# Kernel optimization log

Hardware: AMD Instinct MI355X
Metric: run time of the kernel (lower is better)

## Reference

```python
import jax, jax.numpy as jnp
from jax import lax
import numpy as np

D_MODEL = 1024
BATCH = 16
SEQ = 256
DEPTH = 4
DEC_BATCH = 4
DEC_SEQ = 1024
PAST_LEN = 256

GRID_W = 64
N_MIXERS = 3
N_MLA = (DEPTH + 2) // N_MIXERS
N_CONV = (DEPTH + 1) // N_MIXERS
N_SSD = DEPTH // N_MIXERS

MLA_HEADS = 16
QK_NOPE = 64
QK_ROPE = 32
QK_DIM = QK_NOPE + QK_ROPE
V_HEAD = 64
Q_LORA = 384
KV_LORA = 256
ROPE_AXIS = QK_ROPE // 2
ROPE_BASE = 10000.0
Q_BLOCK = 128

CONV_WIDTH = 31

SSD_INNER = 2 * D_MODEL
SSD_HEADDIM = 64
SSD_HEADS = SSD_INNER // SSD_HEADDIM
SSD_GROUPS = 4
SSD_STATE = 128
SSD_CONV = 5
SSD_CONV_DIM = SSD_INNER + 2 * SSD_GROUPS * SSD_STATE
SSD_IN_DIM = SSD_INNER + SSD_CONV_DIM + 2 * SSD_HEADS
CHUNK = 128

FFN_HIDDEN = ((8 * D_MODEL + 3 * 256 - 1) // (3 * 256)) * 256
EPS = 1e-6


def rmsnorm(x, g):
    x32 = x.astype(jnp.float32)
    y = x32 * lax.rsqrt(jnp.mean(x32 * x32, axis=-1, keepdims=True) + EPS)
    return (y * g.astype(jnp.float32)).astype(x.dtype)


def layernorm(x, g, b):
    x32 = x.astype(jnp.float32)
    xc = x32 - jnp.mean(x32, axis=-1, keepdims=True)
    y = xc * lax.rsqrt(jnp.mean(xc * xc, axis=-1, keepdims=True) + EPS)
    return (y * g.astype(jnp.float32) + b.astype(jnp.float32)).astype(x.dtype)


def adaln(cond, w, b):
    return jnp.split(jax.nn.silu(cond) @ w + b, 6, axis=-1)


def modulate(h, shift, scale):
    return h * (1 + scale) + shift


def swiglu(h, w_in, w_out):
    a, u = jnp.split(h @ w_in, 2, axis=-1)
    return (jax.nn.silu(a) * u) @ w_out


def axial_angles(n_tok):
    rows = n_tok // GRID_W
    row = jnp.repeat(jnp.arange(rows, dtype=jnp.float32), GRID_W)
    col = jnp.tile(jnp.arange(GRID_W, dtype=jnp.float32), rows)
    inv = ROPE_BASE ** (-jnp.arange(0, ROPE_AXIS, 2, dtype=jnp.float32) / ROPE_AXIS)
    return row[:, None] * inv, col[:, None] * inv


def rotate_half(x, ang):
    m = ang.shape[-1]
    cos = jnp.cos(ang)[:, None, :].astype(x.dtype)
    sin = jnp.sin(ang)[:, None, :].astype(x.dtype)
    x1, x2 = x[..., :m], x[..., m:]
    return jnp.concatenate([x1 * cos - x2 * sin, x2 * cos + x1 * sin], axis=-1)


def axial_rope(x, ang_r, ang_c):
    pe = x[..., QK_NOPE:]
    return jnp.concatenate([x[..., :QK_NOPE], rotate_half(pe[..., :ROPE_AXIS], ang_r),
                            rotate_half(pe[..., ROPE_AXIS:], ang_c)], axis=-1)


def attention(q, k, v):
    b, tq, h, dk = q.shape
    scale = dk ** -0.5
    qb = q.reshape(b, tq // Q_BLOCK, Q_BLOCK, h, dk).transpose(1, 0, 2, 3, 4)

    def block(qi):
        s = jnp.einsum('bqhd,bkhd->bhqk', qi, k).astype(jnp.float32) * scale
        p = jax.nn.softmax(s, axis=-1).astype(v.dtype)
        return jnp.einsum('bhqk,bkhd->bqhd', p, v)

    o = lax.map(block, qb)
    return o.transpose(1, 0, 2, 3, 4).reshape(b, tq, h, v.shape[-1])


def mla_queries(h, w_dq, g_q, w_uq, g_qn):
    b, t, _ = h.shape
    q = (rmsnorm(h @ w_dq, g_q) @ w_uq).reshape(b, t, MLA_HEADS, QK_DIM)
    return rmsnorm(q, g_qn)


def mla_kv_latent(h, w_dkv, g_kv):
    kv = h @ w_dkv
    return rmsnorm(kv[..., :KV_LORA], g_kv), kv[..., KV_LORA:]


def mla_keys_values(ckv, kpe, w_ukv, g_kn):
    b, s, _ = ckv.shape
    kv = (ckv @ w_ukv).reshape(b, s, MLA_HEADS, QK_NOPE + V_HEAD)
    k_pe = jnp.broadcast_to(kpe[:, :, None, :], (b, s, MLA_HEADS, QK_ROPE))
    k = jnp.concatenate([kv[..., :QK_NOPE], k_pe], axis=-1)
    return rmsnorm(k, g_kn), kv[..., QK_NOPE:]


def mla_output(q, k, v, w_o):
    b, t = q.shape[:2]
    return attention(q, k, v).reshape(b, t, MLA_HEADS * V_HEAD) @ w_o


def mla_context(h, w_dq, g_q, w_uq, w_dkv, g_kv, w_ukv, g_qn, g_kn, w_o):
    q = mla_queries(h, w_dq, g_q, w_uq, g_qn)
    ckv, kpe = mla_kv_latent(h, w_dkv, g_kv)
    k, v = mla_keys_values(ckv, kpe, w_ukv, g_kn)
    return mla_output(q, k, v, w_o), ckv, kpe


def mla_latent(h, ckv_ctx, kpe_ctx, ang_r, ang_c, w_dq, g_q, w_uq, w_dkv, g_kv, w_ukv, g_qn, g_kn, w_o):
    q = axial_rope(mla_queries(h, w_dq, g_q, w_uq, g_qn), ang_r, ang_c)
    ckv, kpe = mla_kv_latent(h, w_dkv, g_kv)
    k_l, v_l = mla_keys_values(ckv, kpe, w_ukv, g_kn)
    k_l = axial_rope(k_l, ang_r, ang_c)
    k_c, v_c = mla_keys_values(ckv_ctx, kpe_ctx, w_ukv, g_kn)
    k = jnp.concatenate([k_c, k_l], axis=1)
    v = jnp.concatenate([v_c, v_l], axis=1)
    return mla_output(q, k, v, w_o)


def depthwise_conv(x, w, b):
    pad = (w.shape[0] - 1) // 2
    y = lax.conv_general_dilated(x, w[:, None, :], window_strides=(1,), padding=[(pad, pad)],
                                 dimension_numbers=('NWC', 'WIO', 'NWC'),
                                 feature_group_count=x.shape[-1])
    return y + b


def conv_module(h, w_pw1, b_pw1, w_dw, b_dw, g_ln, b_ln, w_pw2, b_pw2):
    a, g = jnp.split(h @ w_pw1 + b_pw1, 2, axis=-1)
    u = a * jax.nn.sigmoid(g)
    u = jax.nn.silu(layernorm(depthwise_conv(u, w_dw, b_dw), g_ln, b_ln))
    return u @ w_pw2 + b_pw2


def ssd_scan(x, dt, a, bm, cm, d_skip, h0):
    f32 = jnp.float32
    b, L, H, P = x.shape
    G, N = bm.shape[-2:]
    R = H // G
    nc = L // CHUNK
    xr = x.astype(f32).reshape(b, nc, CHUNK, G, R, P)
    dtr = dt.reshape(b, nc, CHUNK, G, R)
    br = bm.astype(f32).reshape(b, nc, CHUNK, G, N)
    cr = cm.astype(f32).reshape(b, nc, CHUNK, G, N)
    a_cum = jnp.cumsum(dtr * a.reshape(G, R), axis=2)
    xdt = xr * dtr[..., None]
    ac = jnp.moveaxis(a_cum, 2, -1)
    seg = ac[..., :, None] - ac[..., None, :]
    lower = jnp.tril(jnp.ones((CHUNK, CHUNK), dtype=bool))
    lmat = jnp.exp(jnp.where(lower, seg, -jnp.inf))
    cb = jnp.einsum('bcign,bcjgn->bcgij', cr, br)
    y_diag = jnp.einsum('bcgrij,bcjgrp->bcigrp', cb[:, :, :, None] * lmat, xdt)
    decay_in = jnp.exp(a_cum[:, :, -1:] - a_cum)
    states = jnp.einsum('bcjgn,bcjgrp->bcgrpn', br, xdt * decay_in[..., None])
    chunk_decay = jnp.exp(a_cum[:, :, -1])

    def step(hc, inp):
        st, dec = inp
        return hc * dec[..., None, None] + st, hc

    h_fin, h_prev = lax.scan(step, h0.astype(f32).reshape(b, G, R, P, N),
                             (jnp.moveaxis(states, 1, 0), jnp.moveaxis(chunk_decay, 1, 0)))
    h_prev = jnp.moveaxis(h_prev, 0, 1)
    y_off = jnp.einsum('bcign,bcgrpn->bcigrp', cr, h_prev) * jnp.exp(a_cum)[..., None]
    y = y_diag + y_off + xr * d_skip.astype(f32).reshape(G, R)[..., None]
    return y.reshape(b, L, H, P).astype(x.dtype), h_fin.reshape(b, H, P, N).astype(x.dtype)


def ssd_mixer(h, h0, w_in, w_conv, b_conv, dt_bias, a_log, d_skip, g_norm, w_out):
    b, t, _ = h.shape
    zxbcdt = h @ w_in
    z = zxbcdt[..., :SSD_INNER]
    xbc = jax.nn.silu(depthwise_conv(zxbcdt[..., SSD_INNER:SSD_INNER + SSD_CONV_DIM], w_conv, b_conv))
    dt_raw = zxbcdt[..., SSD_INNER + SSD_CONV_DIM:].reshape(b, t, 2, SSD_HEADS).astype(jnp.float32)
    gn = SSD_GROUPS * SSD_STATE
    x = xbc[..., :SSD_INNER].reshape(b, t, SSD_HEADS, SSD_HEADDIM)
    bm = xbc[..., SSD_INNER:SSD_INNER + gn].reshape(b, t, SSD_GROUPS, SSD_STATE)
    cm = xbc[..., SSD_INNER + gn:].reshape(b, t, SSD_GROUPS, SSD_STATE)
    dt = jax.nn.softplus(dt_raw + dt_bias.astype(jnp.float32))
    a = -jnp.exp(a_log.astype(jnp.float32))
    flip = lambda u: jnp.flip(u, axis=1)
    y_f, s_f = ssd_scan(x, dt[:, :, 0], a[0], bm, cm, d_skip[0], h0[:, 0])
    y_b, s_b = ssd_scan(flip(x), flip(dt[:, :, 1]), a[1], flip(bm), flip(cm), d_skip[1], h0[:, 1])
    y = (y_f + flip(y_b)).reshape(b, t, SSD_INNER)
    yz = (y * jax.nn.silu(z)).reshape(b, t, SSD_GROUPS, SSD_INNER // SSD_GROUPS)
    y = rmsnorm(yz, g_norm.reshape(SSD_GROUPS, SSD_INNER // SSD_GROUPS)).reshape(b, t, SSD_INNER)
    return y @ w_out, jnp.stack([s_f, s_b], axis=1)


def setup_inputs(seed: int = 0) -> dict:
    key = jax.random.key(seed)
    ks = iter(jax.random.split(key, 48))
    f32 = jnp.float32
    D = D_MODEL

    def nrm(shape, scale=1.0):
        return jax.random.normal(next(ks), shape, f32) * scale

    def gain(shape):
        return 1.0 + nrm(shape, 0.05)

    dt0 = jnp.exp(jax.random.uniform(next(ks), (N_SSD, 2, SSD_HEADS), f32,
                                     minval=np.log(0.001), maxval=np.log(0.1)))
    return {
        'x_prompt': nrm((BATCH, SEQ, D)),
        'x_sample': nrm((DEC_BATCH, DEC_SEQ, D)),
        'cache_ckv': nrm((DEC_BATCH, N_MLA, PAST_LEN, KV_LORA)),
        'cache_kpe': nrm((DEC_BATCH, N_MLA, PAST_LEN, QK_ROPE)),
        'state_ssm': nrm((DEC_BATCH, N_SSD, 2, SSD_HEADS, SSD_HEADDIM, SSD_STATE), 0.1),
        'c': nrm((DEC_BATCH, D)),
        'c_ctx': nrm((D,)),
        'w_ada': nrm((DEPTH, D, 6 * D), 0.5 * D ** -0.5),
        'b_ada': nrm((DEPTH, 6 * D), 0.02),
        'g_norm1': gain((DEPTH, D)),
        'g_norm2': gain((DEPTH, D)),
        'mla_w_dq': nrm((N_MLA, D, Q_LORA), D ** -0.5),
        'mla_g_q': gain((N_MLA, Q_LORA)),
        'mla_w_uq': nrm((N_MLA, Q_LORA, MLA_HEADS * QK_DIM), Q_LORA ** -0.5),
        'mla_w_dkv': nrm((N_MLA, D, KV_LORA + QK_ROPE), D ** -0.5),
        'mla_g_kv': gain((N_MLA, KV_LORA)),
        'mla_w_ukv': nrm((N_MLA, KV_LORA, MLA_HEADS * (QK_NOPE + V_HEAD)), KV_LORA ** -0.5),
        'mla_g_qn': gain((N_MLA, QK_DIM)),
        'mla_g_kn': gain((N_MLA, QK_DIM)),
        'mla_w_o': nrm((N_MLA, MLA_HEADS * V_HEAD, D), (MLA_HEADS * V_HEAD) ** -0.5),
        'cv_w_pw1': nrm((N_CONV, D, 2 * D), D ** -0.5),
        'cv_b_pw1': nrm((N_CONV, 2 * D), 0.02),
        'cv_w_dw': nrm((N_CONV, CONV_WIDTH, D), CONV_WIDTH ** -0.5),
        'cv_b_dw': nrm((N_CONV, D), 0.02),
        'cv_g_ln': gain((N_CONV, D)),
# ... rest of the reference not shown
```

## Files before the change

kernel.hip:

```cpp
#include <hip/hip_runtime.h>
#include <cstdint>
#include <cstdio>

constexpr int DM = 1024, T = 8192, TP = 4096;
constexpr int NCTX = 1024;
constexpr int QL = 384, KVL = 256, ROPE = 32, NOPE = 64, QKD = 96, VH = 64, NH = 16;
constexpr int FFH = 2816;
constexpr int SSI = 2048, SSH = 32, SSP = 64, SSN = 128, SSG = 4, SSCD = 3072, SSIN = 5184;
constexpr float EPS = 1e-6f;
constexpr size_t OUT_YP = 0, OUT_CKV = 8388608, OUT_KPE = 10485760, OUT_SSM = 10747904;

__device__ __forceinline__ int cond_of_row(int r) { return r < TP ? 0 : 1 + ((r - TP) >> 10); }
__device__ __forceinline__ void row_pos(int r, int& t, int& L) { if (r < TP) { t = r & 255; L = 256; } else { t = (r - TP) & 1023; L = 1024; } }
__device__ __forceinline__ float softplus_f(float x) { return fmaxf(x, 0.f) + log1pf(expf(-fabsf(x))); }

__device__ __forceinline__ float rope_inv(int i) { return i == 0 ? 1.f : i == 1 ? 0.31622776601683794f : i == 2 ? 0.1f : i == 3 ? 0.031622776601683794f : i == 4 ? 0.01f : i == 5 ? 0.0031622776601683794f : i == 6 ? 0.001f : 0.00031622776601683794f; }

__device__ __forceinline__ int olane() { int l; asm volatile("v_mbcnt_lo_u32_b32 %0, -1, 0\n\tv_mbcnt_hi_u32_b32 %0, -1, %0" : "=v"(l)); return l; }
__device__ __forceinline__ int obid() { int b = blockIdx.x; asm volatile("" : "+s"(b)); return b; }
namespace pg8 {
#define PG8_LAS __attribute__((address_space(3)))
typedef unsigned short bf16_t;
typedef short bf16x8 __attribute__((ext_vector_type(8)));
typedef float f32x4 __attribute__((ext_vector_type(4)));
// ... 1 lines not shown
constexpr int BM = 256, BK = 64, HALF = 128, HTB = HALF * BK * 2  , STAGE_BYTES = 8 * HTB, NXCD = 8, WGM = 8;

__host__ __device__ __forceinline__ int lds_byte(int r, int c) { const int st = (r >> 4) * 2 + (c >> 5), rr = r & 15, cc = c & 31, ob = rr * 64 + cc * 2; return st * 1024 + (ob ^ (((ob >> 9) & 1) << 5)); }
__host__ __device__ __forceinline__ void stage_rc(int b, int& R, int& C) { const int st = b / 1024, sb = b % 1024, swz = sb ^ (((sb >> 9) & 1) << 5); R = (st >> 1) * 16 + swz / 64; C = (st & 1) * 32 + (swz % 64) / 2; }
__host__ __device__ __forceinline__ int perm32(int rho) { const int n = rho >> 4, i = rho & 15; return 8 * (i >> 2) + 4 * n + (i & 3); }

struct Unit { int pm, pn; };
struct Gemm { const bf16_t* A; const bf16_t* Bt; int M, N, K; };

struct StaticOrder {
    int nM, nN, nwg, G, c;
    __host__ __device__ void init(int M, int N, int G_, int c_) { nM = M / BM; nN = N / BM; nwg = nM * nN; G = G_; c = c_; }
    __host__ __device__ bool next(int i, Unit& u) const {
        const long L = (long)i * G + c; if (L >= nwg) return false;
        int wgid = (int)L; { const int q = nwg / NXCD, r = nwg % NXCD, xcd = wgid % NXCD, off = wgid / NXCD; wgid = (xcd < r ? xcd * (q + 1) : r * (q + 1) + (xcd - r) * q) + off; }
        const int nig = WGM * nN, gid = wgid / nig, fm = gid * WGM, gsz = (nM - fm) < WGM ? (nM - fm) : WGM;
        u.pm = fm + ((wgid % nig) % gsz); u.pn = (wgid % nig) / gsz; return true;
    }
    __device__ __forceinline__ void a_ready(const Unit&) const {}
    __device__ __forceinline__ void done(const Unit&) const {}
};
__device__ __forceinline__ unsigned cvt_pk_bf16(float lo, float hi) { unsigned r; asm volatile("v_cvt_pk_bf16_f32 %0, %1, %2" : "=v"(r) : "v"(lo), "v"(hi)); return r; }
typedef unsigned u32x2 __attribute__((ext_vector_type(2)));
__device__ __forceinline__ void st16(void* p, u32x4 v) { *(u32x4*)p = v; }
__device__ __forceinline__ void st16f(void* p, f32x4 v) { *(f32x4*)p = v; }
__device__ __forceinline__ void st8(void* p, u32x2 v) { *(u32x2*)p = v; }
__device__ __forceinline__ float fast_sigmoid(float x) { return __builtin_amdgcn_rcpf(1.f + __builtin_amdgcn_exp2f(-1.4426950408889634f * x)); }

constexpr int SW_LD = 5632;
__device__ __forceinline__ int cond_of_pm(int pm) { return pm < 16 ? 0 : 1 + ((pm - 16) >> 2); }
template <int NBJ> struct EpiF32 {
    static constexpr bool PERM = false, AFTER_DRAIN = false;
    float* C; int ldc; const float* rstat; const float* sw;
    __device__ __forceinline__ void operator()(const f32x4 (&acc)[2][2][4][2], const Unit& u, int wr_, int wc_, int fr_, int fq_) const {
        const int t_ = olane(), wr = wr_, wc = wc_, fr = t_ & 15, fq = t_ >> 4; (void)fr_; (void)fq_;
        const int row0 = u.pm * BM + wr * 64 + fr, col0 = u.pn * (HALF * NBJ) + wc * 32 + 4 * fq;
#pragma unroll
        for (int ai = 0; ai < 2; ++ai)
#pragma unroll
            for (int m = 0; m < 4; ++m) { float* rowp = C + (size_t)(row0 + ai * HALF + m * 16) * ldc + col0;
                const float rs = rstat ? rsqrtf(rstat[row0 + ai * HALF + m * 16] * (1.f / 1024) + 1e-6f) : 1.f; const float* swp = sw ? sw + (size_t)cond_of_pm(u.pm) * SW_LD + col0 : nullptr;
#pragma unroll
                for (int bj = 0; bj < NBJ; ++bj)
#pragma unroll
                    for (int n = 0; n < 2; ++n) { f32x4 v = acc[ai][bj][m][n] * rs; if (swp) v += *(const f32x4*)(swp + bj * HALF + n * 16); st16f(rowp + bj * HALF + n * 16, v); } }
    }
};
struct EpiBf16P {
    static constexpr bool PERM = true, AFTER_DRAIN = false;
    bf16_t* O; int ldc;
    __device__ __forceinline__ void operator()(const f32x4 (&acc)[2][2][4][2], const Unit& u, int wr_, int wc_, int fr_, int fq_) const {
        const int t_ = olane(), wr = wr_, wc = wc_, fr = t_ & 15, fq = t_ >> 4; (void)fr_; (void)fq_;
        const int row0 = u.pm * BM + wr * 64 + fr, col0 = u.pn * BM + wc * 32 + 8 * fq;
#pragma unroll
        for (int ai = 0; ai < 2; ++ai)
#pragma unroll
            for (int m = 0; m < 4; ++m) { bf16_t* rowp = O + (size_t)(row0 + ai * HALF + m * 16) * ldc + col0;
#pragma unroll
                for (int bj = 0; bj < 2; ++bj) { const f32x4 v0 = acc[ai][bj][m][0], v1 = acc[ai][bj][m][1]; u32x4 w;
                    w.x = cvt_pk_bf16(v0[0], v0[1]); w.y = cvt_pk_bf16(v0[2], v0[3]); w.z = cvt_pk_bf16(v1[0], v1[1]); w.w = cvt_pk_bf16(v1[2], v1[3]);
                    st16(rowp + bj * HALF, w); } }
    }
};
struct EpiSsdIn {
    static constexpr bool PERM = true, AFTER_DRAIN = false;
    bf16_t* Z; bf16_t* XP; float* DT; const float* rstat; const float* sw;
    __device__ __forceinline__ void operator()(const f32x4 (&acc)[2][2][4][2], const Unit& u, int wr_, int wc_, int fr_, int fq_) const {
        const int t_ = olane(), wr = wr_, wc = wc_, fr = t_ & 15, fq = t_ >> 4; (void)fr_; (void)fq_;
        const int row0 = u.pm * BM + wr * 64 + fr;
        const float* swp = sw + (size_t)cond_of_pm(u.pm) * SW_LD + u.pn * BM + wc * 32 + 8 * fq;
        if (u.pn < 20) {
            bf16_t* base = u.pn < 8 ? Z : XP; const int ld = u.pn < 8 ? 2048 : 3072, colt = (u.pn < 8 ? u.pn : u.pn - 8) * BM, col0 = colt + wc * 32 + 8 * fq;
#pragma unroll
            for (int ai = 0; ai < 2; ++ai)
#pragma unroll
                for (int m = 0; m < 4; ++m) { bf16_t* rowp = base + (size_t)(row0 + ai * HALF + m * 16) * ld + col0;
                    const float rs = rsqrtf(rstat[row0 + ai * HALF + m * 16] * (1.f / 1024) + 1e-6f);
#pragma unroll
                    for (int bj = 0; bj < 2; ++bj) { const f32x4 v0 = acc[ai][bj][m][0] * rs + *(const f32x4*)(swp + bj * HALF), v1 = acc[ai][bj][m][1] * rs + *(const f32x4*)(swp + bj * HALF + 4); u32x4 w;
                        w.x = cvt_pk_bf16(v0[0], v0[1]); w.y = cvt_pk_bf16(v0[2], v0[3]); w.z = cvt_pk_bf16(v1[0], v1[1]); w.w = cvt_pk_bf16(v1[2], v1[3]);
                        st16(rowp + bj * HALF, w); } }
        } else if (wc < 2) {
#pragma unroll
            for (int ai = 0; ai < 2; ++ai)
#pragma unroll
                for (int m = 0; m < 4; ++m) { float* rp = DT + (size_t)(row0 + ai * HALF + m * 16) * 64 + wc * 32 + 8 * fq;
                    const float rs = rsqrtf(rstat[row0 + ai * HALF + m * 16] * (1.f / 1024) + 1e-6f);
                    st16f(rp, acc[ai][0][m][0] * rs + *(const f32x4*)swp); st16f(rp + 4, acc[ai][0][m][1] * rs + *(const f32x4*)(swp + 4)); }
        }
    }
};
template <int MODE> struct EpiGlu {
    static constexpr bool PERM = false, AFTER_DRAIN = false;
    bf16_t* O; int ldo; const float* bias; int H; const float* rstat; const float* sw;
    __device__ __forceinline__ void operator()(const f32x4 (&acc)[2][2][4][2], const Unit& u, int wr_, int wc_, int fr_, int fq_) const {
        const int t_ = olane(), wr = wr_, wc = wc_, fr = t_ & 15, fq = t_ >> 4; (void)fr_; (void)fq_;
        const int row0 = u.pm * BM + wr * 64 + fr;
#pragma unroll
        for (int bj = 0; bj < 2; ++bj) {
            const int f0 = 16 * (8 * u.pn + 4 * bj + wc) + 4 * fq;
            f32x4 ba = (f32x4){0.f, 0.f, 0.f, 0.f}, bu = ba;
            if (MODE == 1) { ba = *(const f32x4*)(bias + f0); bu = *(const f32x4*)(bias + H + f0); }
            { const float* swp = sw + (size_t)cond_of_pm(u.pm) * SW_LD + u.pn * BM + bj * HALF + wc * 32 + 4 * fq; ba += *(const f32x4*)swp; bu += *(const f32x4*)(swp + 16); }
#pragma unroll
            for (int ai = 0; ai < 2; ++ai)
#pragma unroll
                for (int m = 0; m < 4; ++m) { const float rs = rsqrtf(rstat[row0 + ai * HALF + m * 16] * (1.f / 1024) + 1e-6f);
                    const f32x4 a = acc[ai][bj][m][0] * rs + ba, g = acc[ai][bj][m][1] * rs + bu; float o[4];
#pragma unroll
                    for (int j = 0; j < 4; ++j) o[j] = MODE == 0 ? a[j] * fast_sigmoid(a[j]) * g[j] : a[j] * fast_sigmoid(g[j]);
                    u32x2 w; w.x = cvt_pk_bf16(o[0], o[1]); w.y = cvt_pk_bf16(o[2], o[3]);
                    st8(O + (size_t)(row0 + ai * HALF + m * 16) * ldo + f0, w); }
        }
    }
};
template <int NBJ> struct EpiResid {
    static constexpr bool PERM = false, AFTER_DRAIN = false;
    const float* xlo; const float* xhi; float* xout; const float* mods_l; int g_off; const float* bias;
    bf16_t* XG; const float* GT; float* stat;
    __device__ __forceinline__ void operator()(const f32x4 (&acc)[2][2][4][2], const Unit& u, int wr_, int wc_, int fr_, int fq_) const {
        const int t_ = olane(), wr = wr_, wc = wc_, fr = t_ & 15, fq = t_ >> 4; (void)fr_; (void)fq_;
        const int cond = u.pm < 16 ? 0 : 1 + ((u.pm - 16) >> 2);
        const float* gate = mods_l + (size_t)cond * 6144 + g_off; const float* xin = u.pm < 16 ? xlo : xhi;
        const int row0 = u.pm * BM + wr * 64 + fr, col0 = u.pn * (HALF * NBJ) + wc * 32 + 4 * fq;
        float ss[2][4];
#pragma unroll
        for (int ai = 0; ai < 2; ++ai)
#pragma unroll
            for (int m = 0; m < 4; ++m) ss[ai][m] = 0.f;
        const float* gt = XG ? GT + (size_t)cond * 1024 : nullptr;
#pragma unroll
        for (int bj = 0; bj < NBJ; ++bj)
#pragma unroll
            for (int n = 0; n < 2; ++n) { const int c = col0 + bj * HALF + n * 16; const f32x4 g4 = *(const f32x4*)(gate + c);
                const f32x4 b4 = bias ? *(const f32x4*)(bias + c) : (f32x4){0.f, 0.f, 0.f, 0.f};
                f32x4 G4 = (f32x4){0.f, 0.f, 0.f, 0.f}; if (XG) G4 = *(const f32x4*)(gt + c);
#pragma unroll
                for (int ai = 0; ai < 2; ++ai)
#pragma unroll
                    for (int m = 0; m < 4; ++m) { const size_t off = (size_t)(row0 + ai * HALF + m * 16) * 1024 + c;
                        const f32x4 xo = *(const f32x4*)(xin + off); const f32x4 xn = xo + g4 * (acc[ai][bj][m][n] + b4); st16f(xout + off, xn);
                        if (XG) { const f32x4 xg = xn * G4; u32x2 w; w.x = cvt_pk_bf16(xg[0], xg[1]); w.y = cvt_pk_bf16(xg[2], xg[3]); st8(XG + off, w);
                            ss[ai][m] += (xn[0] * xn[0] + xn[1] * xn[1]) + (xn[2] * xn[2] + xn[3] * xn[3]); } } }
        if (XG) {
#pragma unroll
            for (int ai = 0; ai < 2; ++ai)
#pragma unroll
                for (int m = 0; m < 4; ++m) { float s = ss[ai][m];
                    s += __builtin_bit_cast(float, __builtin_amdgcn_ds_bpermute((t_ ^ 16) << 2, __builtin_bit_cast(int, s)));
                    s += __builtin_bit_cast(float, __builtin_amdgcn_ds_bpermute((t_ ^ 32) << 2, __builtin_bit_cast(int, s)));
                    if (fq == 0) atomicAdd(stat + row0 + ai * HALF + m * 16, s); }
        }
    }
};
template <class Epi, class Sched, bool ALIGN_EPI = false, bool SP2 = false, bool HALFN = false>
__device__ __forceinline__ void gemm_phase(PG8_LAS unsigned char* lds, const Gemm g, const Sched& S, const Epi& E, const int wave_in) {
    const int tid = wave_in * 64 + olane(), wid = __builtin_amdgcn_readfirstlane(tid >> 6), lane = tid & 63, wr = wid >> 2, wc = wid & 3, fr = lane & 15, fq = lane >> 4;
    const int K = g.K, nt = K / BK;
    unsigned voffA[2], voffB[2];
#pragma unroll
    for (int i = 0; i < 2; ++i) { int R, C; stage_rc(tid * 16 + i * 8192, R, C); const int Rb = Epi::PERM ? ((R & ~31) + perm32(R & 31)) : R;
        voffA[i] = (unsigned)(R * K + C) * 2u; voffB[i] = (unsigned)(Rb * K + C) * 2u; }
    const size_t kstep = (size_t)(BK * 2);
    const size_t hstep = (size_t)HALF * K * 2;
// ... 668 lines not shown
#pragma unroll
    for (int bs = 0; bs < 4; ++bs) {
        const a_bf16x8 v0 = (a_bf16x8){vl0[bs][0], vl0[bs][1], vl0[bs][2], vl0[bs][3], vh0[bs][0], vh0[bs][1], vh0[bs][2], vh0[bs][3]}, v1 = (a_bf16x8){vl1[bs][0], vl1[bs][1], vl1[bs][2], vl1[bs][3], vh1[bs][0], vh1[bs][1], vh1[bs][2], vh1[bs][3]};
        const a_bf16x8 pb = __builtin_bit_cast(a_bf16x8, pw[bs]);
        o0 = __builtin_amdgcn_mfma_f32_32x32x16_bf16(v0, pb, o0, 0, 0, 0); o1 = __builtin_amdgcn_mfma_f32_32x32x16_bf16(v1, pb, o1, 0, 0, 0); }
}
__device__ __forceinline__ void ph_attn(Frame& F, const bf16* Q, const bf16* K, const bf16* KV, bf16* AO) {
    const int lane = F.lane, r32 = lane & 31, hi = lane >> 5, wave = F.wave, tid = F.tid;
    LAS unsigned char* lds = F.lds;
    const int kr_a = tid / 12, kp_a = tid % 12, kr_b = (tid + 512) / 12, kp_b = (tid + 512) % 12, vr = tid >> 3, vp = tid & 7;
    const bool has_b = tid < 256;
    for (int uu = F.vcu; uu < 512; uu += F.G) {
        int head, q0, NT, kbase_ctx, kbase_lat;
        if (uu < 256) { const int seq = uu >> 4; head = uu & 15; q0 = seq * 256; NT = 4; kbase_ctx = seq * 256; kbase_lat = 0; }
        else { const int u2 = uu - 256, b = u2 >> 6, qb = u2 & 3; head = (u2 >> 2) & 15; q0 = TP + b * 1024 + qb * 256; NT = 20; kbase_ctx = T + b * 256; kbase_lat = TP + b * 1024; }
        a_bf16x8 qf[6];
        { const bf16* qp = Q + ((size_t)(q0 + wave * 32 + r32) * 16 + head) * 96 + hi * 8;
#pragma unroll
          for (int s = 0; s < 6; ++s) qf[s] = *(const GAS a_bf16x8*)(qp + 16 * s); }
        a_f32x16 o0, o1;
#pragma unroll
        for (int r = 0; r < 16; ++r) { o0[r] = 0.f; o1[r] = 0.f; }
        float m = -INFINITY, l = 0.f;
        v4u ka0, kb0, vv0, ka1, kb1, vv1;
#define AT_LOAD(t, KA, KB2, VV) do { const int kr0_ = (t) < 4 ? kbase_ctx + 64 * (t) : kbase_lat + 64 * ((t) - 4); \
            KA = *(const GAS v4u*)(K + ((size_t)(kr0_ + kr_a) * 16 + head) * 96 + kp_a * 8); \
            if (has_b) KB2 = *(const GAS v4u*)(K + ((size_t)(kr0_ + kr_b) * 16 + head) * 96 + kp_b * 8); \
            VV = *(const GAS v4u*)(KV + (size_t)(kr0_ + vr) * 2048 + head * 128 + 64 + vp * 8); } while (0)
#define AT_STORE(buf, KA, KB2, VV) do { *(LAS v4u*)(lds + (buf) * AT_KB + kr_a * AT_KS + kp_a * 16) = KA; \
            if (has_b) *(LAS v4u*)(lds + (buf) * AT_KB + kr_b * AT_KS + kp_b * 16) = KB2; \
            *(LAS v4u*)(lds + AT_VOFF + (buf) * AT_VB + vr * AT_VS + vp * 16) = VV; } while (0)
        AT_LOAD(0, ka0, kb0, vv0); AT_LOAD(1, ka1, kb1, vv1);
        AT_STORE(0, ka0, kb0, vv0);
        LDS_BARRIER();

#pragma unroll 1
        for (int t = 0; t < NT; t += 2) {
            if (t + 2 < NT) AT_LOAD(t + 2, ka0, kb0, vv0);
            at_tile(F, lds, 0, lane, qf, o0, o1, m, l);
            AT_STORE(1, ka1, kb1, vv1);
            LDS_BARRIER();
            if (t + 3 < NT) AT_LOAD(t + 3, ka1, kb1, vv1);
            at_tile(F, lds, 1, lane, qf, o0, o1, m, l);
            if (t + 2 < NT) AT_STORE(0, ka0, kb0, vv0);
            LDS_BARRIER();
        }
#undef AT_LOAD
#undef AT_STORE
        l += shx(l, lane, 32);
        const float il = 1.f / l;
        bf16* op = AO + (size_t)(q0 + wave * 32 + r32) * 1024 + head * 64 + 4 * hi;
#pragma unroll
        for (int g4 = 0; g4 < 4; ++g4) {
            v2u w0; w0.x = a_cvtpk(o0[4 * g4] * il, o0[4 * g4 + 1] * il); w0.y = a_cvtpk(o0[4 * g4 + 2] * il, o0[4 * g4 + 3] * il); *(GAS v2u*)(op + 8 * g4) = w0;
            v2u w1; w1.x = a_cvtpk(o1[4 * g4] * il, o1[4 * g4 + 1] * il); w1.y = a_cvtpk(o1[4 * g4 + 2] * il, o1[4 * g4 + 3] * il); *(GAS v2u*)(op + 32 + 8 * g4) = w1; }

    }
}
constexpr int SC_ST = 272, SC_XS = 144;
constexpr int SC_C = 0, SC_B = 128 * SC_ST, SC_M = 2 * 128 * SC_ST, SC_H = 3 * 128 * SC_ST, SC_X = SC_H + 64 * SC_ST, SC_XW = SC_X + 128 * SC_XS, SC_ARR = SC_XW + 128 * SC_XS;
static_assert(SC_ARR + 4 * 128 * 4 + 16 <= PTAB_OFF_C, "scan LDS map");
__device__ __forceinline__ int a_crow(int r, int hi) { return (r & 3) + 8 * (r >> 2) + 4 * hi; }
__device__ __forceinline__ void ph_scan(Frame& F, const bf16* xbc, const float* dt, const float* acg, const float* dsk, const float* st0, bf16* y, float* out) {
    const int lane = F.lane, r32 = lane & 31, hi = lane >> 5, wave = F.wave, tid = F.tid;
    LAS unsigned char* lds = F.lds;
    LAS float* acum = (LAS float*)(lds + SC_ARR); LAS float* wj = acum + 128; LAS float* ei = acum + 256; LAS float* dtj = acum + 384; LAS float* misc = acum + 512;
    const int q4 = (lane & 15) >> 2, gg = (lane >> 4) & 1, p4 = lane & 3;
    const int ib = wave >> 1, pb = wave & 1, nb = wave >> 1;
    for (int slot = F.vcu; slot < 256; slot += F.G) {
        const int nitem = slot < 128 ? 1 : 4;
#pragma unroll 1
        for (int ii = 0; ii < nitem; ++ii) {
            int seq, hd;
            if (slot < 128) { seq = 16 + (slot >> 5); hd = slot & 31; } else { const int pi = 4 * (slot - 128) + ii; seq = pi >> 5; hd = pi & 31; }
            const int g = hd >> 3, r0 = seq < 16 ? seq * 256 : TP + (seq - 16) * 1024, nc = seq < 16 ? 2 : 8;
#pragma unroll 1
            for (int dir = 0; dir < 2; ++dir) {
                const float dd = dsk[dir * 32 + hd];
                a_f32x16 hacc;
                if (seq < 16) {
#pragma unroll
                    for (int r = 0; r < 16; ++r) hacc[r] = 0.f;
                } else { const float* s0 = st0 + ((((size_t)(seq - 16) * 2 + dir) * 32 + hd) * 64 + 32 * pb + r32) * 128 + 32 * nb + 4 * hi;
#pragma unroll
                    for (int g4 = 0; g4 < 4; ++g4) { const v4f t4 = *(const GAS v4f*)(s0 + 8 * g4); hacc[4 * g4] = t4.x; hacc[4 * g4 + 1] = t4.y; hacc[4 * g4 + 2] = t4.z; hacc[4 * g4 + 3] = t4.w; } }
#pragma unroll
                for (int g4 = 0; g4 < 4; ++g4) { v2u w; w.x = a_cvtpk(hacc[4 * g4], hacc[4 * g4 + 1]); w.y = a_cvtpk(hacc[4 * g4 + 2], hacc[4 * g4 + 3]);
                    *(LAS v2u*)(lds + SC_H + (32 * pb + r32) * SC_ST + (32 * nb + 8 * g4 + 4 * hi) * 2) = w; }
                v4u cr[4], br[4], xr[2];
#define SC_GLOAD(c_) do { const int row0_ = r0 + (c_) * 128; \
                    _Pragma("unroll") for (int k = 0; k < 4; ++k) { const int q = tid + 512 * k, rr = q >> 4, pp = q & 15; \
                        cr[k] = *(const GAS v4u*)(xbc + (size_t)(row0_ + rr) * 3072 + 2560 + g * 128 + pp * 8); br[k] = *(const GAS v4u*)(xbc + (size_t)(row0_ + rr) * 3072 + 2048 + g * 128 + pp * 8); } \
                    _Pragma("unroll") for (int k = 0; k < 2; ++k) { const int q = tid + 512 * k, rr = q >> 3, pp = q & 7; xr[k] = *(const GAS v4u*)(xbc + (size_t)(row0_ + rr) * 3072 + hd * 64 + pp * 8); } } while (0)
                SC_GLOAD(dir == 0 ? 0 : nc - 1);
#pragma unroll 1
                for (int cc = 0; cc < nc; ++cc) {
                    const int c = dir == 0 ? cc : nc - 1 - cc, row0 = r0 + c * 128;
                    const int e = dir * 32 + hd;
                    const float last = acg[(size_t)(row0 + (dir == 0 ? 127 : 0)) * 64 + e];
                    LDS_BARRIER();
                    if (tid < 128) { const float ac = acg[(size_t)(row0 + tid) * 64 + e], dv = dt[(size_t)(row0 + tid) * 64 + e];
                        acum[tid] = ac; dtj[tid] = dv; ei[tid] = __expf(ac); if (tid == 0) misc[0] = __expf(last); }
#pragma unroll
                    for (int k = 0; k < 4; ++k) { const int q = tid + 512 * k, rr = q >> 4, pp = q & 15; *(LAS v4u*)(lds + SC_C + rr * SC_ST + pp * 16) = cr[k]; *(LAS v4u*)(lds + SC_B + rr * SC_ST + pp * 16) = br[k]; }
#pragma unroll
                    for (int k = 0; k < 2; ++k) { const int q = tid + 512 * k, rr = q >> 3, pp = q & 7; *(LAS v4u*)(lds + SC_X + rr * SC_XS + pp * 16) = xr[k];
                        const float w = dt[(size_t)(row0 + rr) * 64 + e] * __expf(last - acg[(size_t)(row0 + rr) * 64 + e]);
                        v4u s; s.x = a_cvtpk(bflo(xr[k].x) * w, bfhi(xr[k].x) * w); s.y = a_cvtpk(bflo(xr[k].y) * w, bfhi(xr[k].y) * w); s.z = a_cvtpk(bflo(xr[k].z) * w, bfhi(xr[k].z) * w); s.w = a_cvtpk(bflo(xr[k].w) * w, bfhi(xr[k].w) * w);
                        *(LAS v4u*)(lds + SC_XW + rr * SC_XS + pp * 16) = s; }
                    if (cc + 1 < nc) SC_GLOAD(dir == 0 ? cc + 1 : nc - 2 - cc);
                    LDS_BARRIER();
#pragma unroll 1
                    for (int tt = 0; tt < 2; ++tt) {
                        int lt = tt == 0 ? wave : (wave < 2 ? 8 + wave : 10 + (wave - 2));
                        const int ta = lt == 0 ? 0 : lt == 1 ? 0 : lt == 2 ? 0 : lt == 3 ? 0 : lt == 4 ? 1 : lt == 5 ? 1 : lt == 6 ? 1 : lt == 7 ? 2 : lt == 8 ? 2 : lt == 9 ? 3 : lt == 10 ? 1 : lt == 11 ? 2 : lt == 12 ? 2 : lt == 13 ? 3 : lt == 14 ? 3 : 3;
                        const int tb = lt == 0 ? 0 : lt == 1 ? 1 : lt == 2 ? 2 : lt == 3 ? 3 : lt == 4 ? 1 : lt == 5 ? 2 : lt == 6 ? 3 : lt == 7 ? 2 : lt == 8 ? 3 : lt == 9 ? 3 : lt == 10 ? 0 : lt == 11 ? 0 : lt == 12 ? 1 : lt == 13 ? 0 : lt == 14 ? 1 : 2;
                        const int jb = dir == 0 ? ta : tb, ibg = dir == 0 ? tb : ta;
                        const bool dead = lt >= 10;
                        a_f32x16 gt;
#pragma unroll
                        for (int r = 0; r < 16; ++r) gt[r] = 0.f;
                        if (!dead) {
                            const LAS unsigned char* ap = lds + SC_B + (32 * jb + r32) * SC_ST + hi * 16; const LAS unsigned char* bp = lds + SC_C + (32 * ibg + r32) * SC_ST + hi * 16;
#pragma unroll
                            for (int s = 0; s < 8; ++s) gt = __builtin_amdgcn_mfma_f32_32x32x16_bf16(*(const LAS a_bf16x8*)(ap + 32 * s), *(const LAS a_bf16x8*)(bp + 32 * s), gt, 0, 0, 0);
                            const int i = 32 * ibg + r32; const float ai = acum[i];
                            v4f aj[4], dj[4];
#pragma unroll
                            for (int g4 = 0; g4 < 4; ++g4) { aj[g4] = *(const LAS v4f*)(acum + 32 * jb + 8 * g4 + 4 * hi); dj[g4] = *(const LAS v4f*)(dtj + 32 * jb + 8 * g4 + 4 * hi); }
#pragma unroll
                            for (int r = 0; r < 16; ++r) { const int j = 32 * jb + a_crow(r, hi); const bool keep = dir == 0 ? j <= i : j >= i;
                                const float e = __builtin_amdgcn_exp2f(fminf(ai - aj[r >> 2][r & 3], 0.f) * 1.4426950408889634f) * dj[r >> 2][r & 3];
                                gt[r] = keep ? gt[r] * e + (j == i ? dd : 0.f) : 0.f; }
// ... 21 lines not shown
                      v4f e4[4];
#pragma unroll
                      for (int g4 = 0; g4 < 4; ++g4) e4[g4] = *(const LAS v4f*)(ei + 32 * ib + 8 * g4 + 4 * hi);
#pragma unroll
                      for (int r = 0; r < 16; ++r) { const int i = a_crow(r, hi); const float v = yd[r] + e4[r >> 2][r & 3] * yo[r]; yp[(size_t)i * 2048] = (bf16)f2bf(v); } }
                    { const float dec = misc[0];
#pragma unroll
                      for (int r = 0; r < 16; ++r) hacc[r] *= dec;
                      const LAS unsigned char* bq = lds + SC_B + (8 * hi + q4) * SC_ST + (32 * nb + 16 * gg + 4 * p4) * 2; const LAS unsigned char* xq = lds + SC_XW + (8 * hi + q4) * SC_XS + (32 * pb + 16 * gg + 4 * p4) * 2;
#pragma unroll
                      for (int s = 0; s < 8; ++s) { const a_s16x4 bl = a_vtr(bq + (16 * s) * SC_ST), bh = a_vtr(bq + (16 * s + 4) * SC_ST), xl = a_vtr(xq + (16 * s) * SC_XS), xh = a_vtr(xq + (16 * s + 4) * SC_XS);
                          const a_bf16x8 av = (a_bf16x8){bl[0], bl[1], bl[2], bl[3], bh[0], bh[1], bh[2], bh[3]}, bv = (a_bf16x8){xl[0], xl[1], xl[2], xl[3], xh[0], xh[1], xh[2], xh[3]};
                          hacc = __builtin_amdgcn_mfma_f32_32x32x16_bf16(av, bv, hacc, 0, 0, 0); } }
#pragma unroll
                    for (int g4 = 0; g4 < 4; ++g4) { v2u w; w.x = a_cvtpk(hacc[4 * g4], hacc[4 * g4 + 1]); w.y = a_cvtpk(hacc[4 * g4 + 2], hacc[4 * g4 + 3]);
                        *(LAS v2u*)(lds + SC_H + (32 * pb + r32) * SC_ST + (32 * nb + 8 * g4 + 4 * hi) * 2) = w; }
                }
                if (seq < 16) { float* o = out + OUT_SSM + ((((size_t)seq * 2 + dir) * 32 + hd) * 64 + 32 * pb + r32) * 128 + 32 * nb + 4 * hi;
#pragma unroll
                    for (int g4 = 0; g4 < 4; ++g4) { v4f t4; t4.x = hacc[4 * g4]; t4.y = hacc[4 * g4 + 1]; t4.z = hacc[4 * g4 + 2]; t4.w = hacc[4 * g4 + 3]; *(GAS v4f*)(o + 8 * g4) = t4; } }
            }
        }
    }
#undef SC_GLOAD
    LDS_BARRIER();
}

constexpr int NPHASE = 30;
enum Op { OP_P0, OP_NORM1, OP_G_LAT, OP_FIN1, OP_G_QKV, OP_FIN2, OP_ATTN, OP_G_WO, OP_NORM2, OP_G_FF1, OP_G_FF2, OP_G_PW1, OP_DWCONV, OP_G_PW2, OP_G_SSI, OP_SSCONV, OP_SCAN, OP_GATE, OP_G_SSO };
__device__ __forceinline__ void phase_decode(int ph, int& layer, int& op) {
    if (ph == 0) { layer = 0; op = OP_P0; return; }
    if (ph <= 9) { layer = 0; const int r = ph - 1; op = r == 0 ? OP_NORM1 : r == 1 ? OP_G_LAT : r == 2 ? OP_FIN1 : r == 3 ? OP_G_QKV : r == 4 ? OP_FIN2 : r == 5 ? OP_ATTN : r == 6 ? OP_G_WO : r == 7 ? OP_G_FF1 : OP_G_FF2; }
    else if (ph <= 14) { layer = 1; const int r = ph - 10; op = r == 0 ? OP_G_PW1 : r == 1 ? OP_DWCONV : r == 2 ? OP_G_PW2 : r == 3 ? OP_G_FF1 : OP_G_FF2; }
    else if (ph <= 21) { layer = 2; const int r = ph - 15; op = r == 0 ? OP_G_SSI : r == 1 ? OP_SSCONV : r == 2 ? OP_SCAN : r == 3 ? OP_GATE : r == 4 ? OP_G_SSO : r == 5 ? OP_G_FF1 : OP_G_FF2; }
    else { layer = 3; const int r = ph - 22; op = r == 0 ? OP_G_LAT : r == 1 ? OP_FIN1 : r == 2 ? OP_G_QKV : r == 3 ? OP_FIN2 : r == 4 ? OP_ATTN : r == 5 ? OP_G_WO : r == 6 ? OP_G_FF1 : OP_G_FF2; }
}
struct MArgs { const float* in[38]; float* out; unsigned char* ws; int ph_lo, ph_hi; };
constexpr int PTAB_OFF = PTAB_OFF_C;
__global__ void __launch_bounds__(NTHR, 2) mega_fwd(MArgs args) {
    extern __shared__ __attribute__((aligned(16))) unsigned char lds_raw[];
    LAS unsigned char* lds = (LAS unsigned char*)lds_raw;
    volatile LAS unsigned* PT0 = (volatile LAS unsigned*)(lds + PTAB_OFF);
    volatile LAS unsigned* MISC = (volatile LAS unsigned*)(lds + MISC_OFF);
    { const int t0 = threadIdx.x;
      if (t0 < 40) { const unsigned long long p = t0 < 38 ? (unsigned long long)args.in[t0] : t0 == 38 ? (unsigned long long)args.out : (unsigned long long)args.ws;
          PT0[2 * t0] = (unsigned)p; PT0[2 * t0 + 1] = (unsigned)(p >> 32); }
      if (t0 < 64) MISC[t0] = 0u; }
// ... 84 lines not shown
```

Measured before the change: 1.802 ms.

## Deepen attention KV prefetch, cross-item scan prefetch, global-AS epilogue loads

The attention loop now keeps three K/V register tiles in flight instead of two, unrolled by six, so global loads are issued further ahead of the LDS store and compute. The SSD scan prefetches the next chunk's B/C/X together with its dt and cumulative-A scalars, including across direction and item boundaries, which removes serial global scalar loads inside the chunk loop. Epilogue loads and stores are retyped to the global address space and rsqrtf is swapped for the hardware rsq builtin. The cost is extra registers, with some risk to occupancy and spills, and slightly different rsqrt rounding.

Result: no change. 1.800 ms (-0.1%).

```diff
diff --git a/kernel.hip b/kernel.hip
--- a/kernel.hip
+++ b/kernel.hip
@@ -47,9 +47,12 @@
 };
 __device__ __forceinline__ unsigned cvt_pk_bf16(float lo, float hi) { unsigned r; asm volatile("v_cvt_pk_bf16_f32 %0, %1, %2" : "=v"(r) : "v"(lo), "v"(hi)); return r; }
 typedef unsigned u32x2 __attribute__((ext_vector_type(2)));
-__device__ __forceinline__ void st16(void* p, u32x4 v) { *(u32x4*)p = v; }
-__device__ __forceinline__ void st16f(void* p, f32x4 v) { *(f32x4*)p = v; }
-__device__ __forceinline__ void st8(void* p, u32x2 v) { *(u32x2*)p = v; }
+#define PG8_GAS __attribute__((address_space(1)))
+__device__ __forceinline__ void st16(void* p, u32x4 v) { *(PG8_GAS u32x4*)p = v; }
+__device__ __forceinline__ void st16f(void* p, f32x4 v) { *(PG8_GAS f32x4*)p = v; }
+__device__ __forceinline__ void st8(void* p, u32x2 v) { *(PG8_GAS u32x2*)p = v; }
+__device__ __forceinline__ f32x4 ld16f(const float* p) { return *(const PG8_GAS f32x4*)p; }
+__device__ __forceinline__ float ld4f(const float* p) { return *(const PG8_GAS float*)p; }
 __device__ __forceinline__ float fast_sigmoid(float x) { return __builtin_amdgcn_rcpf(1.f + __builtin_amdgcn_exp2f(-1.4426950408889634f * x)); }
 
 constexpr int SW_LD = 5632;
@@ -64,11 +67,11 @@
         for (int ai = 0; ai < 2; ++ai)
 #pragma unroll
             for (int m = 0; m < 4; ++m) { float* rowp = C + (size_t)(row0 + ai * HALF + m * 16) * ldc + col0;
-                const float rs = rstat ? rsqrtf(rstat[row0 + ai * HALF + m * 16] * (1.f / 1024) + 1e-6f) : 1.f; const float* swp = sw ? sw + (size_t)cond_of_pm(u.pm) * SW_LD + col0 : nullptr;
+                const float rs = rstat ? __builtin_amdgcn_rsqf(ld4f(rstat + row0 + ai * HALF + m * 16) * (1.f / 1024) + 1e-6f) : 1.f; const float* swp = sw ? sw + (size_t)cond_of_pm(u.pm) * SW_LD + col0 : nullptr;
 #pragma unroll
                 for (int bj = 0; bj < NBJ; ++bj)
 #pragma unroll
-                    for (int n = 0; n < 2; ++n) { f32x4 v = acc[ai][bj][m][n] * rs; if (swp) v += *(const f32x4*)(swp + bj * HALF + n * 16); st16f(rowp + bj * HALF + n * 16, v); } }
+                    for (int n = 0; n < 2; ++n) { f32x4 v = acc[ai][bj][m][n] * rs; if (swp) v += ld16f(swp + bj * HALF + n * 16); st16f(rowp + bj * HALF + n * 16, v); } }
     }
 };
 struct EpiBf16P {
@@ -100,9 +103,9 @@
             for (int ai = 0; ai < 2; ++ai)
 #pragma unroll
                 for (int m = 0; m < 4; ++m) { bf16_t* rowp = base + (size_t)(row0 + ai * HALF + m * 16) * ld + col0;
-                    const float rs = rsqrtf(rstat[row0 + ai * HALF + m * 16] * (1.f / 1024) + 1e-6f);
-#pragma unroll
-                    for (int bj = 0; bj < 2; ++bj) { const f32x4 v0 = acc[ai][bj][m][0] * rs + *(const f32x4*)(swp + bj * HALF), v1 = acc[ai][bj][m][1] * rs + *(const f32x4*)(swp + bj * HALF + 4); u32x4 w;
+                    const float rs = __builtin_amdgcn_rsqf(ld4f(rstat + row0 + ai * HALF + m * 16) * (1.f / 1024) + 1e-6f);
+#pragma unroll
+                    for (int bj = 0; bj < 2; ++bj) { const f32x4 v0 = acc[ai][bj][m][0] * rs + ld16f(swp + bj * HALF), v1 = acc[ai][bj][m][1] * rs + ld16f(swp + bj * HALF + 4); u32x4 w;
                         w.x = cvt_pk_bf16(v0[0], v0[1]); w.y = cvt_pk_bf16(v0[2], v0[3]); w.z = cvt_pk_bf16(v1[0], v1[1]); w.w = cvt_pk_bf16(v1[2], v1[3]);
                         st16(rowp + bj * HALF, w); } }
         } else if (wc < 2) {
@@ -110,8 +113,8 @@
             for (int ai = 0; ai < 2; ++ai)
 #pragma unroll
                 for (int m = 0; m < 4; ++m) { float* rp = DT + (size_t)(row0 + ai * HALF + m * 16) * 64 + wc * 32 + 8 * fq;
-                    const float rs = rsqrtf(rstat[row0 + ai * HALF + m * 16] * (1.f / 1024) + 1e-6f);
-                    st16f(rp, acc[ai][0][m][0] * rs + *(const f32x4*)swp); st16f(rp + 4, acc[ai][0][m][1] * rs + *(const f32x4*)(swp + 4)); }
+                    const float rs = __builtin_amdgcn_rsqf(ld4f(rstat + row0 + ai * HALF + m * 16) * (1.f / 1024) + 1e-6f);
+                    st16f(rp, acc[ai][0][m][0] * rs + ld16f(swp)); st16f(rp + 4, acc[ai][0][m][1] * rs + ld16f(swp + 4)); }
         }
     }
 };
@@ -125,12 +128,12 @@
         for (int bj = 0; bj < 2; ++bj) {
             const int f0 = 16 * (8 * u.pn + 4 * bj + wc) + 4 * fq;
             f32x4 ba = (f32x4){0.f, 0.f, 0.f, 0.f}, bu = ba;
-            if (MODE == 1) { ba = *(const f32x4*)(bias + f0); bu = *(const f32x4*)(bias + H + f0); }
-            { const float* swp = sw + (size_t)cond_of_pm(u.pm) * SW_LD + u.pn * BM + bj * HALF + wc * 32 + 4 * fq; ba += *(const f32x4*)swp; bu += *(const f32x4*)(swp + 16); }
+            if (MODE == 1) { ba = ld16f(bias + f0); bu = ld16f(bias + H + f0); }
+            { const float* swp = sw + (size_t)cond_of_pm(u.pm) * SW_LD + u.pn * BM + bj * HALF + wc * 32 + 4 * fq; ba += ld16f(swp); bu += ld16f(swp + 16); }
 #pragma unroll
             for (int ai = 0; ai < 2; ++ai)
 #pragma unroll
-                for (int m = 0; m < 4; ++m) { const float rs = rsqrtf(rstat[row0 + ai * HALF + m * 16] * (1.f / 1024) + 1e-6f);
+                for (int m = 0; m < 4; ++m) { const float rs = __builtin_amdgcn_rsqf(ld4f(rstat + row0 + ai * HALF + m * 16) * (1.f / 1024) + 1e-6f);
                     const f32x4 a = acc[ai][bj][m][0] * rs + ba, g = acc[ai][bj][m][1] * rs + bu; float o[4];
 #pragma unroll
                     for (int j = 0; j < 4; ++j) o[j] = MODE == 0 ? a[j] * fast_sigmoid(a[j]) * g[j] : a[j] * fast_sigmoid(g[j]);
@@ -157,14 +160,14 @@
 #pragma unroll
         for (int bj = 0; bj < NBJ; ++bj)
 #pragma unroll
-            for (int n = 0; n < 2; ++n) { const int c = col0 + bj * HALF + n * 16; const f32x4 g4 = *(const f32x4*)(gate + c);
-                const f32x4 b4 = bias ? *(const f32x4*)(bias + c) : (f32x4){0.f, 0.f, 0.f, 0.f};
-                f32x4 G4 = (f32x4){0.f, 0.f, 0.f, 0.f}; if (XG) G4 = *(const f32x4*)(gt + c);
+            for (int n = 0; n < 2; ++n) { const int c = col0 + bj * HALF + n * 16; const f32x4 g4 = ld16f(gate + c);
+                const f32x4 b4 = bias ? ld16f(bias + c) : (f32x4){0.f, 0.f, 0.f, 0.f};
+                f32x4 G4 = (f32x4){0.f, 0.f, 0.f, 0.f}; if (XG) G4 = ld16f(gt + c);
 #pragma unroll
                 for (int ai = 0; ai < 2; ++ai)
 #pragma unroll
                     for (int m = 0; m < 4; ++m) { const size_t off = (size_t)(row0 + ai * HALF + m * 16) * 1024 + c;
-                        const f32x4 xo = *(const f32x4*)(xin + off); const f32x4 xn = xo + g4 * (acc[ai][bj][m][n] + b4); st16f(xout + off, xn);
+                        const f32x4 xo = ld16f(xin + off); const f32x4 xn = xo + g4 * (acc[ai][bj][m][n] + b4); st16f(xout + off, xn);
                         if (XG) { const f32x4 xg = xn * G4; u32x2 w; w.x = cvt_pk_bf16(xg[0], xg[1]); w.y = cvt_pk_bf16(xg[2], xg[3]); st8(XG + off, w);
                             ss[ai][m] += (xn[0] * xn[0] + xn[1] * xn[1]) + (xn[2] * xn[2] + xn[3] * xn[3]); } } }
         if (XG) {
@@ -879,7 +882,7 @@
 #pragma unroll
         for (int r = 0; r < 16; ++r) { o0[r] = 0.f; o1[r] = 0.f; }
         float m = -INFINITY, l = 0.f;
-        v4u ka0, kb0, vv0, ka1, kb1, vv1;
+        v4u ka0, kb0, vv0, ka1, kb1, vv1, ka2, kb2_, vv2;
 #define AT_LOAD(t, KA, KB2, VV) do { const int kr0_ = (t) < 4 ? kbase_ctx + 64 * (t) : kbase_lat + 64 * ((t) - 4); \
             KA = *(const GAS v4u*)(K + ((size_t)(kr0_ + kr_a) * 16 + head) * 96 + kp_a * 8); \
             if (has_b) KB2 = *(const GAS v4u*)(K + ((size_t)(kr0_ + kr_b) * 16 + head) * 96 + kp_b * 8); \
@@ -887,21 +890,24 @@
 #define AT_STORE(buf, KA, KB2, VV) do { *(LAS v4u*)(lds + (buf) * AT_KB + kr_a * AT_KS + kp_a * 16) = KA; \
             if (has_b) *(LAS v4u*)(lds + (buf) * AT_KB + kr_b * AT_KS + kp_b * 16) = KB2; \
             *(LAS v4u*)(lds + AT_VOFF + (buf) * AT_VB + vr * AT_VS + vp * 16) = VV; } while (0)
-        AT_LOAD(0, ka0, kb0, vv0); AT_LOAD(1, ka1, kb1, vv1);
+#define AT_STEP(k, SA, SB, SC, SD_, SE_, SF_, SG, SH, SI) if (t + (k) < NT) { \
+            if (t + (k) + 3 < NT) AT_LOAD(t + (k) + 3, SA, SB, SC);            \
+            at_tile(F, lds, (k) & 1, lane, qf, o0, o1, m, l); \
+            if (t + (k) + 1 < NT) AT_STORE(((k) + 1) & 1, SD_, SE_, SF_);       \
+            LDS_BARRIER(); }
+        AT_LOAD(0, ka0, kb0, vv0); AT_LOAD(1, ka1, kb1, vv1); AT_LOAD(2, ka2, kb2_, vv2);
         AT_STORE(0, ka0, kb0, vv0);
         LDS_BARRIER();
-
 #pragma unroll 1
-        for (int t = 0; t < NT; t += 2) {
-            if (t + 2 < NT) AT_LOAD(t + 2, ka0, kb0, vv0);
-            at_tile(F, lds, 0, lane, qf, o0, o1, m, l);
-            AT_STORE(1, ka1, kb1, vv1);
-            LDS_BARRIER();
-            if (t + 3 < NT) AT_LOAD(t + 3, ka1, kb1, vv1);
-            at_tile(F, lds, 1, lane, qf, o0, o1, m, l);
-            if (t + 2 < NT) AT_STORE(0, ka0, kb0, vv0);
-            LDS_BARRIER();
-        }
+        for (int t = 0; t < NT; t += 6) {
+            AT_STEP(0, ka0, kb0, vv0, ka1, kb1, vv1, 0, 0, 0)
+            AT_STEP(1, ka1, kb1, vv1, ka2, kb2_, vv2, 0, 0, 0)
+            AT_STEP(2, ka2, kb2_, vv2, ka0, kb0, vv0, 0, 0, 0)
+            AT_STEP(3, ka0, kb0, vv0, ka1, kb1, vv1, 0, 0, 0)
+            AT_STEP(4, ka1, kb1, vv1, ka2, kb2_, vv2, 0, 0, 0)
+            AT_STEP(5, ka2, kb2_, vv2, ka0, kb0, vv0, 0, 0, 0)
+        }
+#undef AT_STEP
 #undef AT_LOAD
 #undef AT_STORE
         l += shx(l, lane, 32);
@@ -924,8 +930,19 @@
     LAS float* acum = (LAS float*)(lds + SC_ARR); LAS float* wj = acum + 128; LAS float* ei = acum + 256; LAS float* dtj = acum + 384; LAS float* misc = acum + 512;
     const int q4 = (lane & 15) >> 2, gg = (lane >> 4) & 1, p4 = lane & 3;
     const int ib = wave >> 1, pb = wave & 1, nb = wave >> 1;
+    v4u cr[4], br[4], xr[2];
+    float pdt[2], pac[2], plast, pac_t, pdt_t;
+#define SC_GLOADP(rowb_, g_, hd_, dir_) do { const int row0_ = (rowb_); \
+        _Pragma("unroll") for (int k = 0; k < 4; ++k) { const int q = tid + 512 * k, rr = q >> 4, pp = q & 15; \
+            cr[k] = *(const GAS v4u*)(xbc + (size_t)(row0_ + rr) * 3072 + 2560 + (g_) * 128 + pp * 8); br[k] = *(const GAS v4u*)(xbc + (size_t)(row0_ + rr) * 3072 + 2048 + (g_) * 128 + pp * 8); } \
+        _Pragma("unroll") for (int k = 0; k < 2; ++k) { const int q = tid + 512 * k, rr = q >> 3, pp = q & 7; xr[k] = *(const GAS v4u*)(xbc + (size_t)(row0_ + rr) * 3072 + (hd_) * 64 + pp * 8); \
+            pdt[k] = dt[(size_t)(row0_ + rr) * 64 + (dir_) * 32 + (hd_)]; pac[k] = acg[(size_t)(row0_ + rr) * 64 + (dir_) * 32 + (hd_)]; } \
+        plast = acg[(size_t)(row0_ + ((dir_) == 0 ? 127 : 0)) * 64 + (dir_) * 32 + (hd_)]; \
+        pac_t = acg[(size_t)(row0_ + (tid & 127)) * 64 + (dir_) * 32 + (hd_)]; pdt_t = dt[(size_t)(row0_ + (tid & 127)) * 64 + (dir_) * 32 + (hd_)]; } while (0)
+#define SC_ITEM(slot_, ii_, seq_, hd_) do { if ((slot_) < 128) { seq_ = 16 + ((slot_) >> 5); hd_ = (slot_) & 31; } else { const int pi_ = 4 * ((slot_) - 128) + (ii_); seq_ = pi_ >> 5; hd_ = pi_ & 31; } } while (0)
     for (int slot = F.vcu; slot < 256; slot += F.G) {
         const int nitem = slot < 128 ? 1 : 4;
+        { int seq0, hd0; SC_ITEM(slot, 0, seq0, hd0); SC_GLOADP(seq0 < 16 ? seq0 * 256 : TP + (seq0 - 16) * 1024, hd0 >> 3, hd0, 0); }
 #pragma unroll 1
         for (int ii = 0; ii < nitem; ++ii) {
             int seq, hd;
@@ -944,28 +961,27 @@
 #pragma unroll
                 for (int g4 = 0; g4 < 4; ++g4) { v2u w; w.x = a_cvtpk(hacc[4 * g4], hacc[4 * g4 + 1]); w.y = a_cvtpk(hacc[4 * g4 + 2], hacc[4 * g4 + 3]);
                     *(LAS v2u*)(lds + SC_H + (32 * pb + r32) * SC_ST + (32 * nb + 8 * g4 + 4 * hi) * 2) = w; }
-                v4u cr[4], br[4], xr[2];
-#define SC_GLOAD(c_) do { const int row0_ = r0 + (c_) * 128; \
-                    _Pragma("unroll") for (int k = 0; k < 4; ++k) { const int q = tid + 512 * k, rr = q >> 4, pp = q & 15; \
-                        cr[k] = *(const GAS v4u*)(xbc + (size_t)(row0_ + rr) * 3072 + 2560 + g * 128 + pp * 8); br[k] = *(const GAS v4u*)(xbc + (size_t)(row0_ + rr) * 3072 + 2048 + g * 128 + pp * 8); } \
-                    _Pragma("unroll") for (int k = 0; k < 2; ++k) { const int q = tid + 512 * k, rr = q >> 3, pp = q & 7; xr[k] = *(const GAS v4u*)(xbc + (size_t)(row0_ + rr) * 3072 + hd * 64 + pp * 8); } } while (0)
-                SC_GLOAD(dir == 0 ? 0 : nc - 1);
 #pragma unroll 1
                 for (int cc = 0; cc < nc; ++cc) {
                     const int c = dir == 0 ? cc : nc - 1 - cc, row0 = r0 + c * 128;
                     const int e = dir * 32 + hd;
-                    const float last = acg[(size_t)(row0 + (dir == 0 ? 127 : 0)) * 64 + e];
+                    const float last = plast;
                     LDS_BARRIER();
-                    if (tid < 128) { const float ac = acg[(size_t)(row0 + tid) * 64 + e], dv = dt[(size_t)(row0 + tid) * 64 + e];
+                    if (tid < 128) { const float ac = pac_t, dv = pdt_t;
                         acum[tid] = ac; dtj[tid] = dv; ei[tid] = __expf(ac); if (tid == 0) misc[0] = __expf(last); }
 #pragma unroll
                     for (int k = 0; k < 4; ++k) { const int q = tid + 512 * k, rr = q >> 4, pp = q & 15; *(LAS v4u*)(lds + SC_C + rr * SC_ST + pp * 16) = cr[k]; *(LAS v4u*)(lds + SC_B + rr * SC_ST + pp * 16) = br[k]; }
 #pragma unroll
                     for (int k = 0; k < 2; ++k) { const int q = tid + 512 * k, rr = q >> 3, pp = q & 7; *(LAS v4u*)(lds + SC_X + rr * SC_XS + pp * 16) = xr[k];
-                        const float w = dt[(size_t)(row0 + rr) * 64 + e] * __expf(last - acg[(size_t)(row0 + rr) * 64 + e]);
+                        const float w = pdt[k] * __expf(last - pac[k]);
                         v4u s; s.x = a_cvtpk(bflo(xr[k].x) * w, bfhi(xr[k].x) * w); s.y = a_cvtpk(bflo(xr[k].y) * w, bfhi(xr[k].y) * w); s.z = a_cvtpk(bflo(xr[k].z) * w, bfhi(xr[k].z) * w); s.w = a_cvtpk(bflo(xr[k].w) * w, bfhi(xr[k].w) * w);
                         *(LAS v4u*)(lds + SC_XW + rr * SC_XS + pp * 16) = s; }
-                    if (cc + 1 < nc) SC_GLOAD(dir == 0 ? cc + 1 : nc - 2 - cc);
+                    { int nrow = 0, nhd = hd, ndir = dir; bool hn = true;
+                      if (cc + 1 < nc) nrow = r0 + (dir == 0 ? cc + 1 : nc - 2 - cc) * 128;
+                      else if (dir == 0) { nrow = r0 + (nc - 1) * 128; ndir = 1; }
+                      else if (ii + 1 < nitem) { int seqn; SC_ITEM(slot, ii + 1, seqn, nhd); nrow = seqn < 16 ? seqn * 256 : TP + (seqn - 16) * 1024; ndir = 0; }
+                      else hn = false;
+                      if (hn) SC_GLOADP(nrow, nhd >> 3, nhd, ndir); }
                     LDS_BARRIER();
 #pragma unroll 1
                     for (int tt = 0; tt < 2; ++tt) {
@@ -1033,7 +1049,8 @@
             }
         }
     }
-#undef SC_GLOAD
+#undef SC_GLOADP
+#undef SC_ITEM
     LDS_BARRIER();
 }
 
```
